# Performance work log

Hardware: AMD Instinct MI355X
Metric: run time of the kernel (lower is better)

The kernel has to match this reference:

```python
"""Two-layer hybrid decoder trunk with sandwich RMSNorm.

Layer 0 (even): one combined input projection feeds two parallel head groups,
  A = chunked gated DeltaNet (short causal conv on q/k/v, per-head decay, delta rule)
  B = S5-style complex-diagonal SSM (groups of 16 channels -> 64 complex states, ZOH,
      associative scan, Re(C x) + D u, GELU + half-GLU).
  Each group output is multiplied by its own SiLU gate path; outputs are concatenated
  and sent through one output projection.
Layer 1 (odd): short gated convolution mixer C, y = B * conv3(C * h), SiLU gate path,
  output projection.
Every sub-layer: x <- x + RMSNorm_post(mixer(RMSNorm_pre(x))).
Input x: (BATCH, SEQ, D_MODEL) float32. Output: (BATCH, SEQ, D_MODEL).
"""
import math
import jax
import jax.numpy as jnp
from jax import lax
import numpy as np

D_MODEL = 1024
BATCH = 2
SEQ = 8192
DEPTH = 2

N_EVEN = (DEPTH + 1) // 2
N_ODD = DEPTH // 2
RMS_EPS = 1e-6

GDN_HEADS = 8
GDN_DK = 128
GDN_DV = 128
GDN_CONV = 4
GDN_CHUNK = 64
GDN_QK = GDN_HEADS * GDN_DK
GDN_V = GDN_HEADS * GDN_DV

S5_WIDTH = D_MODEL
S5_GROUP = 16
S5_GROUPS = S5_WIDTH // S5_GROUP
S5_STATE = 64
S5_MIN_NEG = 1e-4

EVEN_SIZES = (2 * GDN_QK + GDN_V, GDN_V, GDN_HEADS, GDN_HEADS, S5_WIDTH, S5_WIDTH)
EVEN_PROJ = sum(EVEN_SIZES)
EVEN_MIX = GDN_V + S5_WIDTH

SC_WIDTH = 2 * D_MODEL
SC_CONV = 3


def rms_norm(x, w):
    xf = x.astype(jnp.float32)
    xf = xf * lax.rsqrt(jnp.mean(xf * xf, axis=-1, keepdims=True) + RMS_EPS)
    return (xf * w.astype(jnp.float32)).astype(x.dtype)


def l2_normalize(x):
    return x * lax.rsqrt(jnp.sum(x * x, axis=-1, keepdims=True) + RMS_EPS)


def causal_dwconv(x, w):
    k, c = w.shape
    return lax.conv_general_dilated(
        x, w[:, None, :], window_strides=(1,), padding=[(k - 1, 0)],
        dimension_numbers=("NWC", "WIO", "NWC"), feature_group_count=c)


def split_cols(t, sizes):
    idx = [int(i) for i in np.cumsum(sizes)[:-1]]
    return jnp.split(t, idx, axis=-1)


def gated_delta_rule_chunked(q, k, v, beta, g):
    """q,k: (B,S,H,Dk)  v: (B,S,H,Dv)  beta,g: (B,S,H) float32; g is log-decay (<=0).
    S_t = exp(g_t) S_{t-1} (I - beta_t k_t k_t^T) + beta_t k_t v_t^T,  o_t = S_t^T q_t."""
    bsz, s, h, dk = q.shape
    dv = v.shape[-1]
    c = GDN_CHUNK
    n = s // c

    def to_chunks(t):
        t = t.reshape((bsz, n, c, h) + t.shape[3:])
        return jnp.moveaxis(t, 3, 1)

    q, k, v, beta, g = (to_chunks(t) for t in (q, k, v, beta, g))
    gc = jnp.cumsum(g, axis=-1)
    causal = jnp.tril(jnp.ones((c, c), dtype=bool))
    strict = jnp.tril(jnp.ones((c, c), dtype=bool), -1)
    decay = jnp.exp(jnp.where(causal, gc[..., :, None] - gc[..., None, :], -jnp.inf))
    kb = k * beta[..., None]
    lower = jnp.where(strict, jnp.einsum("bhncd,bhnmd->bhncm", kb, k) * decay, 0.0)
    eye = jnp.eye(c, dtype=jnp.float32)
    rhs = jnp.concatenate([v * beta[..., None], kb * jnp.exp(gc)[..., None]], axis=-1)
    sol = lax.linalg.triangular_solve(lower + eye, rhs, left_side=True, lower=True,
                                      unit_diagonal=True)
    u_c, w_c = sol[..., :dv], sol[..., dv:]
    attn = jnp.einsum("bhncd,bhnmd->bhncm", q, k) * decay
    q_dec = q * jnp.exp(gc)[..., None]
    k_dec = k * jnp.exp(gc[..., -1:] - gc)[..., None]
    g_last = jnp.exp(gc[..., -1])

    def step(state, xs):
        q_n, a_n, u_n, w_n, k_n, gl_n = xs
        v_new = u_n - jnp.einsum("bhcd,bhde->bhce", w_n, state)
        o_n = (jnp.einsum("bhcd,bhde->bhce", q_n, state)
               + jnp.einsum("bhcm,bhme->bhce", a_n, v_new))
        state = state * gl_n[..., None, None] + jnp.einsum("bhcd,bhce->bhde", k_n, v_new)
        return state, o_n

    xs = tuple(jnp.moveaxis(t, 2, 0) for t in (q_dec, attn, u_c, w_c, k_dec, g_last))
    state0 = jnp.zeros((bsz, h, dk, dv), jnp.float32)
    _, o = lax.scan(step, state0, xs)
    return o.transpose(1, 0, 3, 2, 4).reshape(bsz, s, h, dv)


def _complex_affine_combine(e1, e2):
    a1r, a1i, b1r, b1i = e1
    a2r, a2i, b2r, b2i = e2
    return (a2r * a1r - a2i * a1i,
            a2r * a1i + a2i * a1r,
            a2r * b1r - a2i * b1i + b2r,
            a2r * b1i + a2i * b1r + b2i)


def s5_ssm(u, lam_re, lam_im, b_re, b_im, c_re, c_im, log_dt, d):
    """u: (B,S,W). Per group g: x_t = Abar x_{t-1} + Bbar u_t (complex, 64 states),
    y_t = Re(C x_t) + D u_t."""
    bsz, s, _ = u.shape
    f32 = jnp.float32
    uf = u.astype(f32).reshape(bsz, s, S5_GROUPS, S5_GROUP)
    lr = jnp.minimum(lam_re.astype(f32), -S5_MIN_NEG)
    li = lam_im.astype(f32)
    dt = jnp.exp(log_dt.astype(f32))[:, None]
    mag = jnp.exp(lr * dt)
    ab_re = mag * jnp.cos(li * dt)
    ab_im = mag * jnp.sin(li * dt)
    den = lr * lr + li * li
    nr, ni = ab_re - 1.0, ab_im
    f_re = (nr * lr + ni * li) / den
    f_im = (ni * lr - nr * li) / den
    br, bi = b_re.astype(f32), b_im.astype(f32)
    bb_re = f_re[..., None] * br - f_im[..., None] * bi
    bb_im = f_re[..., None] * bi + f_im[..., None] * br
    bu_re = jnp.einsum("bsgh,gph->bsgp", uf, bb_re)
    bu_im = jnp.einsum("bsgh,gph->bsgp", uf, bb_im)
    a_re = jnp.broadcast_to(ab_re, (1, s, S5_GROUPS, S5_STATE))
    a_im = jnp.broadcast_to(ab_im, (1, s, S5_GROUPS, S5_STATE))
    _, _, x_re, x_im = lax.associative_scan(
        _complex_affine_combine, (a_re, a_im, bu_re, bu_im), axis=1)
    y = (jnp.einsum("bsgp,ghp->bsgh", x_re, c_re.astype(f32))
         - jnp.einsum("bsgp,ghp->bsgh", x_im, c_im.astype(f32)))
    y = y.reshape(bsz, s, S5_WIDTH) + d.astype(f32) * u.astype(f32)
    return y.astype(u.dtype)


def even_mixer(h, w_in, conv_w, a_log, dt_bias, gdn_norm_w, lam_re, lam_im,
               b_re, b_im, c_re, c_im, log_dt, s5_d, w_glu, w_out):
    bsz, s, _ = h.shape
    f32 = jnp.float32
    proj = h @ w_in
    qkv, z_a, b_raw, a_raw, u, z_b = split_cols(proj, EVEN_SIZES)
    qkv = jax.nn.silu(causal_dwconv(qkv, conv_w))
    q, k, v = split_cols(qkv, (GDN_QK, GDN_QK, GDN_V))
    q = l2_normalize(q.astype(f32).reshape(bsz, s, GDN_HEADS, GDN_DK)) * (GDN_DK ** -0.5)
    k = l2_normalize(k.astype(f32).reshape(bsz, s, GDN_HEADS, GDN_DK))
    v = v.astype(f32).reshape(bsz, s, GDN_HEADS, GDN_DV)
    beta = jax.nn.sigmoid(b_raw.astype(f32))
    g = -jnp.exp(a_log.astype(f32)) * jax.nn.softplus(a_raw.astype(f32) + dt_bias.astype(f32))
    o = gated_delta_rule_chunked(q, k, v, beta, g)
    o = rms_norm(o, gdn_norm_w).reshape(bsz, s, GDN_V).astype(h.dtype)
    y_a = o * jax.nn.silu(z_a)
    y = jax.nn.gelu(s5_ssm(u, lam_re, lam_im, b_re, b_im, c_re, c_im, log_dt, s5_d))
    y = y * jax.nn.sigmoid(y @ w_glu)
    y_b = y * jax.nn.silu(z_b)
    return jnp.concatenate([y_a, y_b], axis=-1) @ w_out


def odd_mixer(h, w_in, conv_w, w_out):
    gb, gc, hv, z = split_cols(h @ w_in, (SC_WIDTH, SC_WIDTH, SC_WIDTH, SC_WIDTH))
    y = gb * causal_dwconv(gc * hv, conv_w)
    return (y * jax.nn.silu(z)) @ w_out


def setup_inputs(seed: int = 0) -> dict:
    key = jax.random.key(seed)
    ks = jax.random.split(key, 24)
    f32 = jnp.float32
    nrm = lambda k, shp, sc: jax.random.normal(k, shp, f32) * sc
    log_lo, log_hi = math.log(1e-3), math.log(1e-1)
    dt0 = jnp.exp(jax.random.uniform(ks[5], (N_EVEN, GDN_HEADS), f32, log_lo, log_hi))
    lam_im0 = jnp.pi * jnp.arange(S5_STATE, dtype=f32)
    return {
        "x": nrm(ks[0], (BATCH, SEQ, D_MODEL), 1.0),
        "norm_pre": 1.0 + nrm(ks[1], (DEPTH, D_MODEL), 0.02),
        "norm_post": 1.0 + nrm(ks[2], (DEPTH, D_MODEL), 0.02),
        "w_in_even": nrm(ks[3], (N_EVEN, D_MODEL, EVEN_PROJ), D_MODEL ** -0.5),
        "conv_qkv": nrm(ks[4], (N_EVEN, GDN_CONV, 2 * GDN_QK + GDN_V), GDN_CONV ** -0.5),
        "a_log": jnp.log(jax.random.uniform(ks[6], (N_EVEN, GDN_HEADS), f32, 1.0, 16.0)),
        "dt_bias": dt0 + jnp.log(-jnp.expm1(-dt0)),
        "gdn_norm_w": 1.0 + nrm(ks[7], (N_EVEN, GDN_DV), 0.02),
        "s5_lam_re": -0.5 + nrm(ks[8], (N_EVEN, S5_GROUPS, S5_STATE), 1e-3),
        "s5_lam_im": lam_im0 + nrm(ks[9], (N_EVEN, S5_GROUPS, S5_STATE), 1e-3),
        "s5_b_re": nrm(ks[10], (N_EVEN, S5_GROUPS, S5_STATE, S5_GROUP), (2 * S5_GROUP) ** -0.5),
        "s5_b_im": nrm(ks[11], (N_EVEN, S5_GROUPS, S5_STATE, S5_GROUP), (2 * S5_GROUP) ** -0.5),
        "s5_c_re": nrm(ks[12], (N_EVEN, S5_GROUPS, S5_GROUP, S5_STATE), S5_STATE ** -0.5),
        "s5_c_im": nrm(ks[13], (N_EVEN, S5_GROUPS, S5_GROUP, S5_STATE), S5_STATE ** -0.5),
        "s5_log_dt": jax.random.uniform(ks[14], (N_EVEN, S5_GROUPS), f32, log_lo, log_hi),
        "s5_d": nrm(ks[15], (N_EVEN, S5_WIDTH), 1.0),
        "w_glu": nrm(ks[16], (N_EVEN, S5_WIDTH, S5_WIDTH), S5_WIDTH ** -0.5),
        "w_out_even": nrm(ks[17], (N_EVEN, EVEN_MIX, D_MODEL), EVEN_MIX ** -0.5),
        "w_in_odd": nrm(ks[18], (N_ODD, D_MODEL, 4 * SC_WIDTH), D_MODEL ** -0.5),
        "conv_short": nrm(ks[19], (N_ODD, SC_CONV, SC_WIDTH), SC_CONV ** -0.5),
        "w_out_odd": nrm(ks[20], (N_ODD, SC_WIDTH, D_MODEL), SC_WIDTH ** -0.5),
    }


def reference(x, norm_pre, norm_post, w_in_even, conv_qkv, a_log, dt_bias, gdn_norm_w,
              s5_lam_re, s5_lam_im, s5_b_re, s5_b_im, s5_c_re, s5_c_im, s5_log_dt, s5_d,
              w_glu, w_out_even, w_in_odd, conv_short, w_out_odd):
    for layer in range(DEPTH):
        i = layer // 2
        h = rms_norm(x, norm_pre[layer])
        if layer % 2 == 0:
            y = even_mixer(h, w_in_even[i], conv_qkv[i], a_log[i], dt_bias[i], gdn_norm_w[i],
                           s5_lam_re[i], s5_lam_im[i], s5_b_re[i], s5_b_im[i],
                           s5_c_re[i], s5_c_im[i], s5_log_dt[i], s5_d[i],
                           w_glu[i], w_out_even[i])
        else:
            y = odd_mixer(h, w_in_odd[i], conv_short[i], w_out_odd[i])
        x = x + rms_norm(y, norm_post[layer]).astype(x.dtype)
    return x
```

## Files before the change

### kernel.hip

```cpp
#include <hip/hip_runtime.h>
#include <hip/hip_cooperative_groups.h>
#include <cstdio>
namespace cg = cooperative_groups;

#define LAS __attribute__((address_space(3)))
typedef unsigned short bf16_t;
typedef short bf16x8 __attribute__((ext_vector_type(8)));
typedef float f32x4 __attribute__((ext_vector_type(4)));
typedef float f32x16 __attribute__((ext_vector_type(16)));
typedef unsigned u32x4 __attribute__((ext_vector_type(4)));
typedef unsigned u32x2 __attribute__((ext_vector_type(2)));

constexpr int TOK = 16384, DM = 1024, SEQ = 8192;
constexpr int NP1 = 6400;
constexpr int NIT = 2048;

constexpr size_t OFF_WT1 = 0;
constexpr size_t OFF_WTG = OFF_WT1 + (size_t)NP1 * 1024 * 2;
constexpr size_t OFF_WTO0 = OFF_WTG + (size_t)1024 * 1024 * 2;
constexpr size_t OFF_WT2 = OFF_WTO0 + (size_t)1024 * 2048 * 2;
constexpr size_t OFF_WTO1 = OFF_WT2 + (size_t)8192 * 1024 * 2;
constexpr size_t OFF_H = OFF_WTO1 + (size_t)1024 * 2048 * 2;
constexpr size_t OFF_QKV = OFF_H + (size_t)TOK * 1024 * 2;
constexpr size_t OFF_UU = OFF_QKV + (size_t)TOK * 3072 * 2;
constexpr size_t OFF_WB = OFF_UU + (size_t)TOK * 1024 * 2;
constexpr size_t OFF_ATT = OFF_WB + (size_t)NIT * 8192 * 2;
constexpr size_t OFF_HALO = OFF_ATT + (size_t)NIT * 4096 * 2;
constexpr size_t OFF_BA = OFF_HALO + (size_t)256 * 3 * 3072 * 2;
constexpr size_t OFF_GL = OFF_BA + (size_t)TOK * 16 * 4;
constexpr size_t OFF_BAR = OFF_GL + (size_t)NIT * 4;
constexpr size_t WS_END = OFF_BAR + 16384;
constexpr size_t OFF_YMIX = OFF_QKV;
constexpr size_t OFF_P = OFF_QKV;
constexpr size_t OFF_Q = OFF_QKV + (size_t)TOK * 2048 * 2;
static_assert(OFF_Q + (size_t)TOK * 2048 * 2 <= OFF_WB, "Q overlaps live data");
static_assert(WS_END <= (size_t)256 * 1024 * 1024, "workspace too big");

constexpr int LDS_BYTES = 157696;

struct Prm {
    const float* in[21];
    float* out;
    unsigned char* ws;
    int ph_lo, ph_hi;
};

__device__ __forceinline__ float bf2f(bf16_t b) { return __uint_as_float(((unsigned)b) << 16); }
__device__ __forceinline__ bf16_t f2bf(float f) { unsigned u = __float_as_uint(f); u += 0x7FFFu + ((u >> 16) & 1u); return (bf16_t)(u >> 16); }
typedef __bf16 bf16v2_t __attribute__((ext_vector_type(2)));
typedef float f32x2_t __attribute__((ext_vector_type(2)));
__device__ __forceinline__ unsigned pk2(float lo, float hi) { const f32x2_t v = {lo, hi}; return __builtin_bit_cast(unsigned, __builtin_convertvector(v, bf16v2_t)); }
__device__ __forceinline__ float lo2f(unsigned u) { return __uint_as_float(u << 16); }
__device__ __forceinline__ float hi2f(unsigned u) { return __uint_as_float(u & 0xFFFF0000u); }
__device__ __forceinline__ float sigmoidf_(float x) { return 1.0f / (1.0f + __expf(-x)); }
__device__ __forceinline__ float siluf_(float x) { return x / (1.0f + __expf(-x)); }
__device__ __forceinline__ float wave_sum(float v) {
#pragma unroll
    for (int o = 32; o >= 1; o >>= 1) v += __shfl_xor(v, o);
    return v;
}
__device__ __forceinline__ u32x4 pack8(f32x4 a, f32x4 b) { u32x4 r; r.x = pk2(a[0], a[1]); r.y = pk2(a[2], a[3]); r.z = pk2(b[0], b[1]); r.w = pk2(b[2], b[3]); return r; }

namespace pg8 {
constexpr int BM = 256, BK = 64, HALF = 128, HTB = HALF * BK * 2, STAGE_BYTES = 8 * HTB, NXCD = 8, WGM = 8;
__device__ __forceinline__ int lds_byte(int r, int c) { const int st = (r >> 4) * 2 + (c >> 5), rr = r & 15, cc = c & 31, ob = rr * 64 + cc * 2; return st * 1024 + (ob ^ (((ob >> 9) & 1) << 5)); }
__device__ __forceinline__ void stage_rc(int b, int& R, int& C) { const int st = b / 1024, sb = b % 1024, swz = sb ^ (((sb >> 9) & 1) << 5); R = (st >> 1) * 16 + swz / 64; C = (st & 1) * 32 + (swz % 64) / 2; }
__device__ __forceinline__ int perm32(int rho) { const int n = rho >> 4, i = rho & 15; return 8 * (i >> 2) + 4 * n + (i & 3); }
struct Unit { int pm, pn; };
struct Gemm { const bf16_t* A; const bf16_t* Bt; int M, N, K; const bf16_t* A2; int lda, ks; };
struct StaticOrder {
    int nM, nN, nwg, G, c;
    __device__ void init(int M, int N, int G_, int c_) { nM = M / BM; nN = N / BM; nwg = nM * nN; G = G_; c = c_; }
    __device__ bool next(int i, Unit& u) const {
        const long L = (long)i * G + c; if (L >= nwg) return false;
        int wgid = (int)L; { const int q = nwg / NXCD, r = nwg % NXCD, xcd = wgid % NXCD, off = wgid / NXCD; wgid = (xcd < r ? xcd * (q + 1) : r * (q + 1) + (xcd - r) * q) + off; }
        const int nig = WGM * nN, gid = wgid / nig, fm = gid * WGM, gsz = (nM - fm) < WGM ? (nM - fm) : WGM;
        u.pm = fm + ((wgid % nig) % gsz); u.pn = (wgid % nig) / gsz; return true;
    }
};

template <class Epi>
__device__ __forceinline__ void gemm_phase(LAS unsigned char* lds, const Gemm g, const StaticOrder& S, const Epi& E) {
    const int tid = threadIdx.x, wid = __builtin_amdgcn_readfirstlane(tid >> 6), lane = tid & 63, wr = wid >> 2, wc = wid & 3, fr = lane & 15, fq = lane >> 4;
    const int K = g.K, nt = K / BK;
    unsigned voffA[2], voffB[2];
#pragma unroll
    for (int i = 0; i < 2; ++i) { int R, C; stage_rc(tid * 16 + i * 8192, R, C); const int Rb = Epi::PERM ? ((R & ~31) + perm32(R & 31)) : R;
        voffA[i] = (unsigned)(R * g.lda + C) * 2u; voffB[i] = (unsigned)(Rb * K + C) * 2u; }
    const size_t kstep = (size_t)(BK * 2);
    const size_t hstep = (size_t)HALF * K * 2;
    const size_t tstep = 2 * hstep;
    const size_t hstepA = (size_t)HALF * g.lda * 2, tstepA = 2 * hstepA;
    const int ks = g.ks; const ptrdiff_t a2off = (const char*)g.A2 - (const char*)g.A - (ptrdiff_t)ks * (ptrdiff_t)kstep;
    const unsigned ldsw = (unsigned)wid * 1024u;
    const int aoff = lds_byte(wr * 64 + fr, fq * 8), boff = lds_byte(wc * 32 + fr, fq * 8);
#define PG8_SA(b, h) (((b) * 2 + (h)) * HTB)
#define PG8_SB(b, h) ((4 + (b) * 2 + (h)) * HTB)
#define PG8_STAGE(bufoff, gbase, voff) do { _Pragma("unroll") for (int _i = 0; _i < 2; ++_i) \
        __builtin_amdgcn_global_load_lds((const unsigned*)((const char*)(gbase) + (voff)[_i]), (LAS unsigned*)(lds + (bufoff) + ldsw + _i * 8192), 16, 0, 0); } while (0)
#define PG8_LDA(dst, b, h) do { _Pragma("unroll") for (int m = 0; m < 4; ++m) _Pragma("unroll") for (int k = 0; k < 2; ++k) dst[m][k] = *(const LAS bf16x8*)(lds + PG8_SA(b, h) + aoff + m * 2048 + k * 1024); } while (0)
#define PG8_LDB(dst, b, h) do { _Pragma("unroll") for (int n = 0; n < 2; ++n) _Pragma("unroll") for (int k = 0; k < 2; ++k) dst[n][k] = *(const LAS bf16x8*)(lds + PG8_SB(b, h) + boff + n * 2048 + k * 1024); } while (0)
#define PG8_MMA(ai, bj, At, Bt) do { __builtin_amdgcn_s_setprio(1); _Pragma("unroll") for (int m = 0; m < 4; ++m) _Pragma("unroll") for (int n = 0; n < 2; ++n) _Pragma("unroll") for (int k = 0; k < 2; ++k) \
        acc[ai][bj][m][n] = __builtin_amdgcn_mfma_f32_16x16x32_bf16(Bt[n][k], At[m][k], acc[ai][bj][m][n], 0, 0, 0); __builtin_amdgcn_s_setprio(0); } while (0)
#define PG8_WAIT_V(n) asm volatile("s_waitcnt vmcnt(" #n ")" ::: "memory")
#define PG8_WAIT_L(n) asm volatile("s_waitcnt lgkmcnt(" #n ")" ::: "memory")
#define PG8_BAR __builtin_amdgcn_s_barrier()
#define PG8_SCHED __builtin_amdgcn_sched_barrier(0)
    Unit cur, nxt; int ui = 0;
    if (!S.next(0, cur)) return;
    f32x4 acc[2][2][4][2];
#pragma unroll
    for (int a = 0; a < 2; ++a)
#pragma unroll
        for (int b = 0; b < 2; ++b)
#pragma unroll
            for (int m = 0; m < 4; ++m)
#pragma unroll
                for (int n = 0; n < 2; ++n) acc[a][b][m][n] = (f32x4){0.f, 0.f, 0.f, 0.f};
    bf16x8 At[4][2], B0[2][2], B1[2][2];
    const char* cA = (const char*)g.A + (size_t)cur.pm * tstepA; const char* cB = (const char*)g.Bt + (size_t)cur.pn * tstep;
    PG8_STAGE(PG8_SB(0, 0), cB, voffB); PG8_STAGE(PG8_SA(0, 0), cA, voffA); PG8_STAGE(PG8_SB(0, 1), cB + hstep, voffB); PG8_STAGE(PG8_SA(0, 1), cA + hstepA, voffA);
    if (wr == 1) PG8_BAR;
    PG8_WAIT_V(4); PG8_BAR;
    PG8_STAGE(PG8_SB(1, 0), cB + kstep, voffB); PG8_STAGE(PG8_SA(1, 0), cA + kstep, voffA); PG8_STAGE(PG8_SB(1, 1), cB + hstep + kstep, voffB);
    PG8_WAIT_V(6); PG8_BAR;
    for (;;) {
        const bool has_next = S.next(ui + 1, nxt);
        const char* nA = has_next ? (const char*)g.A + (size_t)nxt.pm * tstepA : cA; const char* nB = has_next ? (const char*)g.Bt + (size_t)nxt.pn * tstep : cB;
        for (int t = 0; t < nt; t += 2) {
            const bool last = (t == nt - 2);
            const char* a1 = cA + (size_t)(t + 1) * kstep + ((t + 1) >= ks ? a2off : 0);
            const char* a2 = last ? nA : cA + (size_t)(t + 2) * kstep + ((t + 2) >= ks ? a2off : 0); const char* b2 = last ? nB : cB + (size_t)(t + 2) * kstep;
            const char* a3 = last ? nA + kstep : cA + (size_t)(t + 3) * kstep + ((t + 3) >= ks ? a2off : 0); const char* b3 = b2 + kstep;
            PG8_LDB(B0, 0, 0); PG8_SCHED; PG8_LDA(At, 0, 0); PG8_STAGE(PG8_SA(1, 1), a1 + hstepA, voffA);
            PG8_WAIT_L(8); PG8_BAR; PG8_WAIT_L(0); PG8_MMA(0, 0, At, B0); PG8_BAR; PG8_SCHED;
            PG8_LDB(B1, 0, 1); PG8_STAGE(PG8_SB(0, 0), b2, voffB);
            PG8_BAR; PG8_WAIT_L(0); PG8_MMA(0, 1, At, B1); PG8_BAR;
            PG8_LDA(At, 0, 1); PG8_STAGE(PG8_SA(0, 0), a2, voffA);
            PG8_BAR; PG8_WAIT_L(0); PG8_MMA(1, 0, At, B0); PG8_BAR; PG8_SCHED;
            PG8_STAGE(PG8_SB(0, 1), b2 + hstep, voffB);
            PG8_WAIT_V(6); PG8_BAR; PG8_MMA(1, 1, At, B1); PG8_BAR;
            PG8_LDB(B0, 1, 0); PG8_SCHED; PG8_LDA(At, 1, 0); PG8_STAGE(PG8_SA(0, 1), a2 + hstepA, voffA);
            PG8_WAIT_L(8); PG8_BAR; PG8_WAIT_L(0); PG8_MMA(0, 0, At, B0); PG8_BAR; PG8_SCHED;
            PG8_LDB(B1, 1, 1); PG8_STAGE(PG8_SB(1, 0), b3, voffB);
            PG8_BAR; PG8_WAIT_L(0); PG8_MMA(0, 1, At, B1); PG8_BAR;
            PG8_LDA(At, 1, 1); PG8_STAGE(PG8_SA(1, 0), a3, voffA);
            PG8_BAR; PG8_WAIT_L(0); PG8_MMA(1, 0, At, B0); PG8_BAR; PG8_SCHED;
            PG8_STAGE(PG8_SB(1, 1), b3 + hstep, voffB);
            PG8_WAIT_V(6); PG8_BAR; PG8_MMA(1, 1, At, B1); PG8_BAR;
        }
        E(acc, cur, wr, wc, fr, fq);
        if (!has_next) break;
#pragma unroll
        for (int a = 0; a < 2; ++a)
#pragma unroll
            for (int b = 0; b < 2; ++b)
#pragma unroll
                for (int m = 0; m < 4; ++m)
#pragma unroll
                    for (int n = 0; n < 2; ++n) acc[a][b][m][n] = (f32x4){0.f, 0.f, 0.f, 0.f};
        cur = nxt; cA = nA; cB = nB; ++ui;
    }
    PG8_WAIT_V(0);
    if (wr == 0) PG8_BAR;
    PG8_BAR;
#undef PG8_SA
#undef PG8_SB
#undef PG8_STAGE
#undef PG8_LDA
#undef PG8_LDB
#undef PG8_MMA
#undef PG8_WAIT_V
#undef PG8_WAIT_L
#undef PG8_BAR
#undef PG8_SCHED
}
}
using pg8::Unit;

struct Epi1 {
    static constexpr bool PERM = true;
    bf16_t* QKV; bf16_t* SZA; bf16_t* UU; bf16_t* SZB; float* BA; bf16_t* HALO;
    __device__ __forceinline__ void operator()(const f32x4 (&acc)[2][2][4][2], const Unit& u, int wr, int wc, int fr_, int fq_) const {
        int lane = (int)(threadIdx.x & 63); asm volatile("" : "+v"(lane));
        const int fr = lane & 15, fq = lane >> 4; (void)fr_; (void)fq_;
        const int row0 = u.pm * 256 + wr * 64 + fr, pn = u.pn;
#pragma unroll
        for (int ai = 0; ai < 2; ++ai)
#pragma unroll
            for (int m = 0; m < 4; ++m) {
                const size_t row = (size_t)(row0 + ai * 128 + m * 16);
#pragma unroll
                for (int bj = 0; bj < 2; ++bj) {
                    const int colt = 128 * bj + 32 * wc + 8 * fq;
                    f32x4 v0 = acc[ai][bj][m][0], v1 = acc[ai][bj][m][1];
                    if (pn < 12) {
                        const int c = pn * 256 + colt; const u32x4 pk = pack8(v0, v1);
                        *(u32x4*)(QKV + row * 3072 + c) = pk;
                        if (m == 3 && fr >= 13) *(u32x4*)(HALO + ((row >> 6) * 3 + (fr - 13)) * 3072 + c) = pk;
                    } else if (pn < 16) {
#pragma unroll
                        for (int e = 0; e < 4; ++e) { v0[e] = siluf_(v0[e]); v1[e] = siluf_(v1[e]); }
                        *(u32x4*)(SZA + row * 1024 + (pn - 12) * 256 + colt) = pack8(v0, v1);
                    } else if (pn < 20) {
                        *(u32x4*)(UU + row * 1024 + (pn - 16) * 256 + colt) = pack8(v0, v1);
                    } else if (pn < 24) {
#pragma unroll
                        for (int e = 0; e < 4; ++e) { v0[e] = siluf_(v0[e]); v1[e] = siluf_(v1[e]); }
                        *(u32x4*)(SZB + row * 1024 + (pn - 20) * 256 + colt) = pack8(v0, v1);
                    } else if (colt < 16) {
                        *(f32x4*)(BA + row * 16 + colt) = v0; *(f32x4*)(BA + row * 16 + colt + 4) = v1;
                    }
                }
            }
    }
};
struct EpiGlu {
    static constexpr bool PERM = true;
    const bf16_t* Y5; bf16_t* SZB;
    __device__ __forceinline__ void operator()(const f32x4 (&acc)[2][2][4][2], const Unit& u, int wr, int wc, int fr, int fq) const {
        const int row0 = u.pm * 256 + wr * 64 + fr;
#pragma unroll
        for (int ai = 0; ai < 2; ++ai)
#pragma unroll
            for (int m = 0; m < 4; ++m) {
                const size_t row = (size_t)(row0 + ai * 128 + m * 16);
// ... 175 lines not shown
    }
    for (int blk = 0; blk < 16; ++blk) {
        const size_t t0 = tok0 + (size_t)blk * 32;
        const bf16x8 ucur = ua;
        bf16_t ucuro[8];
        if (OUT) {
#pragma unroll
            for (int i = 0; i < 8; ++i) ucuro[i] = uo[i];
        }
        if (blk < 15) {
            ua = *(const bf16x8*)(UU + (t0 + 32 + n) * 1024 + 16 * g + 8 * hh);
            if (OUT) {
#pragma unroll
                for (int mt = 0; mt < 2; ++mt)
#pragma unroll
                    for (int j = 0; j < 4; ++j) uo[mt * 4 + j] = UU[(t0 + 32 + 16 * mt + 4 * fq + j) * 1024 + 16 * g + fr];
            }
        }
        f32x16 acc[4];
#pragma unroll
        for (int tl = 0; tl < 4; ++tl) {
            f32x16 z;
#pragma unroll
            for (int i = 0; i < 16; ++i) z[i] = 0.f;
            acc[tl] = __builtin_amdgcn_mfma_f32_32x32x16_bf16(ucur, C.BB[tl], z, 0, 0, 0);
        }
#pragma unroll
        for (int tp = 0; tp < 2; ++tp) {
            f32x16& re = acc[2 * tp]; f32x16& im = acc[2 * tp + 1];
            const float a1r = C.ar[tp][0], a1i = C.ai[tp][0];
#pragma unroll
            for (int q = 0; q < 4; ++q)
#pragma unroll
                for (int r = 1; r < 4; ++r) {
                    const float pr = re[4 * q + r - 1], pi = im[4 * q + r - 1];
                    re[4 * q + r] += a1r * pr - a1i * pi; im[4 * q + r] += a1r * pi + a1i * pr;
                }
            float cr = st[tp][0], ci = st[tp][1];
            const float a4r = C.ar[tp][3], a4i = C.ai[tp][3];
#pragma unroll
            for (int q = 0; q < 4; ++q) {
                const float tr = re[4 * q + 3] + a4r * cr - a4i * ci, ti = im[4 * q + 3] + a4r * ci + a4i * cr;
                const float o0r = bcast_lo(tr), o0i = bcast_lo(ti);
                const float xr = hh ? o0r : cr, xi = hh ? o0i : ci;
                if (OUT) {
#pragma unroll
                    for (int r = 0; r < 4; ++r) { const float kr = C.ar[tp][r], ki = C.ai[tp][r];
                        re[4 * q + r] += kr * xr - ki * xi; im[4 * q + r] += kr * xi + ki * xr; }
                } else {
                    re[4 * q + 3] += a4r * xr - a4i * xi; im[4 * q + 3] += a4r * xi + a4i * xr;
                }
                cr = bcast_hi(re[4 * q + 3]); ci = bcast_hi(im[4 * q + 3]);
            }
            st[tp][0] = cr; st[tp][1] = ci;
        }
        if (OUT) {
            asm volatile("s_waitcnt lgkmcnt(0)" ::: "memory");
#pragma unroll
            for (int tp = 0; tp < 2; ++tp)
#pragma unroll
                for (int i = 0; i < 16; ++i) {
                    const int t = 8 * (i >> 2) + 4 * hh + (i & 3);
                    *(unsigned*)(sX + t * 136 + 2 * (n + 32 * tp)) = pk2(acc[2 * tp][i], acc[2 * tp + 1][i]);
                }
            asm volatile("s_waitcnt lgkmcnt(0)" ::: "memory");
            __builtin_amdgcn_wave_barrier();
#pragma unroll
            for (int mt = 0; mt < 2; ++mt) {
                f32x4 y = (f32x4){0.f, 0.f, 0.f, 0.f};
#pragma unroll
                for (int ks = 0; ks < 4; ++ks) {
                    const bf16x8 xa = *(const bf16x8*)(sX + (16 * mt + fr) * 136 + 32 * ks + 8 * fq);
                    y = __builtin_amdgcn_mfma_f32_16x16x32_bf16(xa, C.CC[ks], y, 0, 0, 0);
                }
#pragma unroll
                for (int j = 0; j < 4; ++j) {
                    float v = y[j] + C.dco * bf2f(ucuro[mt * 4 + j]);
                    const float inner = 0.7978845608028654f * (v + 0.044715f * v * v * v);
                    v = v / (1.0f + __expf(-2.0f * inner));
                    UU[(t0 + 16 * mt + 4 * fq + j) * 1024 + 16 * g + fr] = f2bf(v);
                }
            }
            asm volatile("s_waitcnt lgkmcnt(0)" ::: "memory");
            __builtin_amdgcn_wave_barrier();
        }
    }
}

__device__ __forceinline__ void phase_s5(const Prm& p, unsigned char* lds, int bg) {
    const int b = bg >> 6, g = bg & 63;
    const int tid = threadIdx.x, wv = tid >> 6, lane = tid & 63, n = lane & 31, hh = lane >> 5, fr = lane & 15, fq = lane >> 4;
    bf16_t* sX = (bf16_t*)(lds + wv * 8704);
    float* sXE = (float*)(lds + 8 * 8704);
    bf16_t* UU = (bf16_t*)(p.ws + OFF_UU);
    const float* lam_re = p.in[8]; const float* lam_im = p.in[9]; const float* b_re = p.in[10]; const float* b_im = p.in[11];
    const float* c_re = p.in[12]; const float* c_im = p.in[13];
    S5C C;
    const double dt = exp_d((double)p.in[14][g]);
    float fre[2], fim[2];
#pragma unroll
    for (int tp = 0; tp < 2; ++tp) {
        const int pp = n + 32 * tp;
        const double lr = (double)fminf(lam_re[g * 64 + pp], -1e-4f), li = (double)lam_im[g * 64 + pp];
#pragma unroll
        for (int k = 0; k < 4; ++k) { double sn, cs; sincos_d(li * dt * (k + 1), sn, cs); const double mag = exp_d(lr * dt * (k + 1)); C.ar[tp][k] = (float)(mag * cs); C.ai[tp][k] = (float)(mag * sn); }
        { double sn, cs; sincos_d(li * dt * 512.0, sn, cs); const double mag = exp_d(lr * dt * 512.0); C.a512r[tp] = (float)(mag * cs); C.a512i[tp] = (float)(mag * sn); }
        double sn, cs; sincos_d(li * dt, sn, cs);
        const double mag = exp_d(lr * dt), abr = mag * cs, abi = mag * sn;
        const double den = lr * lr + li * li, nr = abr - 1.0, ni = abi;
        fre[tp] = (float)((nr * lr + ni * li) / den); fim[tp] = (float)((ni * lr - nr * li) / den);
    }
#pragma unroll
    for (int tl = 0; tl < 4; ++tl) {
        const int tp = tl >> 1, ri = tl & 1, pp = n + 32 * tp;
#pragma unroll
        for (int j = 0; j < 8; ++j) {
            const int ch = 8 * hh + j;
            const float br = b_re[(g * 64 + pp) * 16 + ch], bi = b_im[(g * 64 + pp) * 16 + ch];
            const float v = ri == 0 ? fre[tp] * br - fim[tp] * bi : fre[tp] * bi + fim[tp] * br;
            C.BB[tl][j] = (short)f2bf(v);
        }
    }
#pragma unroll
    for (int ks = 0; ks < 4; ++ks)
#pragma unroll
        for (int j = 0; j < 8; ++j) {
            const int k = 32 * ks + 8 * fq + j, pp = k >> 1, ri = k & 1;
            const float v = ri == 0 ? c_re[(g * 16 + fr) * 64 + pp] : -c_im[(g * 16 + fr) * 64 + pp];
            C.CC[ks][j] = (short)f2bf(v);
        }
    C.dco = p.in[15][16 * g + fr];
    for (int rd = 0; rd < 2; ++rd) {
        const int chunk = wv + 8 * rd;
        float st[2][2] = {{0.f, 0.f}, {0.f, 0.f}};
        s5_chunk<false>(C, UU, b, g, chunk, st, sX, lane);
        if (hh == 0) {
#pragma unroll
            for (int tp = 0; tp < 2; ++tp) { sXE[(chunk * 64 + n + 32 * tp) * 2 + 0] = st[tp][0]; sXE[(chunk * 64 + n + 32 * tp) * 2 + 1] = st[tp][1]; }
        }
    }
    __syncthreads();
    for (int rd = 0; rd < 2; ++rd) {
        const int chunk = wv + 8 * rd;
        float st[2][2] = {{0.f, 0.f}, {0.f, 0.f}};
        for (int c2 = 0; c2 < chunk; ++c2) {
#pragma unroll
            for (int tp = 0; tp < 2; ++tp) {
                const float er = sXE[(c2 * 64 + n + 32 * tp) * 2 + 0], ei = sXE[(c2 * 64 + n + 32 * tp) * 2 + 1];
                const float nr = C.a512r[tp] * st[tp][0] - C.a512i[tp] * st[tp][1] + er, ni = C.a512r[tp] * st[tp][1] + C.a512i[tp] * st[tp][0] + ei;
                st[tp][0] = nr; st[tp][1] = ni;
            }
        }
        s5_chunk<true>(C, UU, b, g, chunk, st, sX, lane);
    }
    __syncthreads();
}

__device__ __forceinline__ void phase_gdn_prep(const Prm& p, unsigned char* lds, int it0, int nrounds) {
    const int tid0 = threadIdx.x, hb = tid0 >> 8;
    unsigned char* base = lds + hb * 76800;
    bf16_t* sQ = (bf16_t*)base;
    bf16_t* sK = (bf16_t*)(base + 17408);
    bf16_t* sV = (bf16_t*)(base + 2 * 17408);
    float* sL = (float*)(base + 3 * 17408);
    float* sBeta = (float*)(base + 4 * 17408);
    float* sGc = sBeta + 64; float* sEg = sGc + 64; float* sBE = sEg + 64;
    float* sCW = sBE + 64;
    bf16_t* QKV = (bf16_t*)(p.ws + OFF_QKV); const bf16_t* HALO = (const bf16_t*)(p.ws + OFF_HALO);
    const float* BA = (const float*)(p.ws + OFF_BA); float* GL = (float*)(p.ws + OFF_GL);
    bf16_t* WB = (bf16_t*)(p.ws + OFF_WB); bf16_t* ATT = (bf16_t*)(p.ws + OFF_ATT);
    const float* convw = p.in[4];
    for (int rd = 0; rd < nrounds; ++rd) {
        int tid = tid0; asm volatile("" : "+v"(tid));
        const int ht = tid & 255, hw = (tid >> 6) & 3, lane = tid & 63, fr = lane & 15, fq = lane >> 4;
        const int it = it0 + rd * 2 + hb;
        const int b = it >> 10, h = (it >> 7) & 7, nc = it & 127;
        const size_t tokb = (size_t)b * SEQ + (size_t)nc * 64;
#pragma unroll
        for (int i = 0; i < 6; ++i) { const int idx = ht + 256 * i, s3 = idx >> 9, tap = (idx >> 7) & 3, ch = idx & 127; sCW[idx] = convw[tap * 3072 + s3 * 1024 + h * 128 + ch]; }
        __syncthreads();
        {
            const int t0 = (ht >> 4) * 4, cgp = ht & 15;
#pragma unroll 1
            for (int s = 0; s < 3; ++s) {
                const int col = s * 1024 + h * 128 + cgp * 8;
                u32x4 xr[7];
#pragma unroll
                for (int i = 0; i < 7; ++i) {
                    const int tt = t0 - 3 + i;
                    xr[i] = (u32x4){0u, 0u, 0u, 0u};
                    if (tt >= 0) xr[i] = *(const u32x4*)(QKV + (tokb + tt) * 3072 + col);
                    else if (nc > 0) xr[i] = *(const u32x4*)(HALO + ((size_t)(b * 128 + nc - 1) * 3 + (3 + tt)) * 3072 + col);
                }
                f32x4 w0[4], w1[4];
#pragma unroll
                for (int j = 0; j < 4; ++j) { w0[j] = *(const f32x4*)(sCW + s * 512 + j * 128 + cgp * 8); w1[j] = *(const f32x4*)(sCW + s * 512 + j * 128 + cgp * 8 + 4); }
                float o[4][8], ss[4];
#pragma unroll
                for (int tk = 0; tk < 4; ++tk) {
                    float a[8];
#pragma unroll
                    for (int e = 0; e < 8; ++e) a[e] = 0.f;
#pragma unroll
                    for (int j = 0; j < 4; ++j) {
                        const u32x4 xv = xr[tk + j];
                        a[0] += w0[j][0] * lo2f(xv.x); a[1] += w0[j][1] * hi2f(xv.x); a[2] += w0[j][2] * lo2f(xv.y); a[3] += w0[j][3] * hi2f(xv.y);
                        a[4] += w1[j][0] * lo2f(xv.z); a[5] += w1[j][1] * hi2f(xv.z); a[6] += w1[j][2] * lo2f(xv.w); a[7] += w1[j][3] * hi2f(xv.w);
                    }
                    float acc2 = 0.f;
#pragma unroll
                    for (int e = 0; e < 8; ++e) { const float v = siluf_(a[e]); o[tk][e] = v; acc2 += v * v; }
                    ss[tk] = acc2;
                }
                bf16_t* dst = (s == 0 ? sQ : (s == 1 ? sK : sV)) + t0 * 136 + cgp * 8;
#pragma unroll
                for (int tk = 0; tk < 4; ++tk) {
                    float sc = 1.0f;
                    if (s < 2) { float q = ss[tk]; q += __shfl_xor(q, 1); q += __shfl_xor(q, 2); q += __shfl_xor(q, 4); q += __shfl_xor(q, 8); sc = rsqrtf(q + 1e-6f) * (s == 0 ? 0.08838834764831845f : 1.0f); }
                    u32x4 pk;
                    pk.x = pk2(o[tk][0] * sc, o[tk][1] * sc); pk.y = pk2(o[tk][2] * sc, o[tk][3] * sc); pk.z = pk2(o[tk][4] * sc, o[tk][5] * sc); pk.w = pk2(o[tk][6] * sc, o[tk][7] * sc);
                    *(u32x4*)(dst + tk * 136) = pk;
                }
            }
        }
        if (hw == 0) {
            const size_t tg = tokb + lane;
            const float braw = BA[tg * 16 + h], araw = BA[tg * 16 + 8 + h];
            const float beta = 1.0f / (1.0f + expf(-braw));
            const float xx = araw + p.in[6][h];
            const float sp = xx > 20.f ? xx : log1pf(expf(xx));
            float gg = -expf(p.in[5][h]) * sp;
#pragma unroll
            for (int off = 1; off < 64; off <<= 1) { const float o = __shfl_up(gg, off); if (lane >= off) gg += o; }
            sBeta[lane] = beta; sGc[lane] = gg; sEg[lane] = expf(gg); sBE[lane] = beta * expf(gg);
            if (lane == 63) GL[it] = expf(gg);
        }
        __syncthreads();
        {
            bf16x8 aK[4], aQ[4];
#pragma unroll
            for (int ks = 0; ks < 4; ++ks) { aK[ks] = *(const bf16x8*)(sK + (16 * hw + fr) * 136 + 32 * ks + 8 * fq); aQ[ks] = *(const bf16x8*)(sQ + (16 * hw + fr) * 136 + 32 * ks + 8 * fq); }
#pragma unroll
            for (int nt = 0; nt < 4; ++nt) {
                f32x4 kk = (f32x4){0.f, 0.f, 0.f, 0.f}, qk = (f32x4){0.f, 0.f, 0.f, 0.f};
#pragma unroll
                for (int ks = 0; ks < 4; ++ks) {
                    const bf16x8 bK = *(const bf16x8*)(sK + (16 * nt + fr) * 136 + 32 * ks + 8 * fq);
                    kk = __builtin_amdgcn_mfma_f32_16x16x32_bf16(aK[ks], bK, kk, 0, 0, 0);
                    qk = __builtin_amdgcn_mfma_f32_16x16x32_bf16(aQ[ks], bK, qk, 0, 0, 0);
                }
                const int mcol = 16 * nt + fr; const float gm = sGc[mcol];
#pragma unroll
                for (int j = 0; j < 4; ++j) {
                    const int c = 16 * hw + 4 * fq + j;
                    const float dec = __expf(fminf(sGc[c] - gm, 0.f));
                    sL[c * 68 + mcol] = (mcol < c) ? kk[j] * sBeta[c] * dec : 0.f;
                    ATT[(size_t)it * 4096 + c * 64 + mcol] = f2bf((mcol <= c) ? qk[j] * dec : 0.f);
                }
            }
        }
        __syncthreads();
        {
            f32x2_t xv[32];
#define X_(i) (xv[(i) >> 1][(i) & 1])
            const bool isU = ht < 128; const int jc = ht & 127;
            const bf16_t* src = isU ? sV : sK;
            const float* fac = isU ? sBeta : sBE;
#pragma unroll
            for (int cb = 0; cb < 16; ++cb) {
                f32x2_t a2[4];
#pragma unroll
                for (int r = 0; r < 4; ++r) { a2[r].x = bf2f(src[(4 * cb + r) * 136 + jc]) * fac[4 * cb + r]; a2[r].y = 0.f; }
                const f32x4 d1 = *(const f32x4*)(sL + (4 * cb + 1) * 68 + 4 * cb), d2 = *(const f32x4*)(sL + (4 * cb + 2) * 68 + 4 * cb), d3 = *(const f32x4*)(sL + (4 * cb + 3) * 68 + 4 * cb);
                const int nb = (cb + 1) / 2;
                f32x4 lb[2][4][2];
#define SOLVE_LOAD(mb_, buf_) do { _Pragma("unroll") for (int q = 0; q < 2; ++q) _Pragma("unroll") for (int r = 0; r < 4; ++r) \
                    if (2 * (mb_) + q < cb) lb[buf_][r][q] = *(const f32x4*)(sL + (4 * cb + r) * 68 + 4 * (2 * (mb_) + q)); } while (0)
                if (nb > 0) SOLVE_LOAD(0, 0);
#pragma unroll
                for (int mb = 0; mb < nb; ++mb) {
                    if (mb + 1 < nb) SOLVE_LOAD(mb + 1, (mb + 1) & 1);
                    __builtin_amdgcn_sched_barrier(0);
#pragma unroll
                    for (int q = 0; q < 2; ++q)
#pragma unroll
                        for (int r = 0; r < 4; ++r)
                            if (2 * mb + q < cb) { const f32x4 l = lb[mb & 1][r][q]; const int m2 = 2 * (2 * mb + q);
                                a2[r] -= (f32x2_t){l[0], l[1]} * xv[m2]; a2[r] -= (f32x2_t){l[2], l[3]} * xv[m2 + 1]; }
                    __builtin_amdgcn_sched_barrier(0);
                }
#undef SOLVE_LOAD
                const float a0 = a2[0].x + a2[0].y, a1 = a2[1].x + a2[1].y, a2s = a2[2].x + a2[2].y, a3 = a2[3].x + a2[3].y;
                const float y0 = a0, y1 = a1 - d1[0] * y0, y2 = a2s - d2[0] * y0 - d2[1] * y1, y3 = a3 - d3[0] * y0 - d3[1] * y1 - d3[2] * y2;
                xv[2 * cb] = (f32x2_t){y0, y1}; xv[2 * cb + 1] = (f32x2_t){y2, y3};
            }
            if (isU) {
                const int w8 = jc >> 4, nn = jc & 15;
#pragma unroll
                for (int rq = 0; rq < 4; ++rq)
#pragma unroll
                    for (int pc = 0; pc < 2; ++pc) {
                        const int c0 = 32 * pc + 8 * rq;
                        u32x4 o; o.x = pk2(X_(c0 + 0), X_(c0 + 1)); o.y = pk2(X_(c0 + 2), X_(c0 + 3)); o.z = pk2(X_(c0 + 4), X_(c0 + 5)); o.w = pk2(X_(c0 + 6), X_(c0 + 7));
                        const int L = ((w8 * 2 + pc) * 64 + rq * 16 + nn) * 8;
                        *(u32x4*)(QKV + (tokb + (L >> 7)) * 3072 + 2048 + h * 128 + (L & 127)) = o;
                    }
// ... 187 lines not shown
#pragma unroll
        for (int j = 0; j < 8; ++j)
            r[j] = pk2(o[2 * j] * rstd * gw[16 * w + 2 * j] * lo2f(zz[j]), o[2 * j + 1] * rstd * gw[16 * w + 2 * j + 1] * hi2f(zz[j]));
        *(u32x4*)(SZA + tok * 1024 + h * 128 + 16 * w) = (u32x4){r[0], r[1], r[2], r[3]};
        *(u32x4*)(SZA + tok * 1024 + h * 128 + 16 * w + 8) = (u32x4){r[4], r[5], r[6], r[7]};
        __syncthreads();
    }
}
__device__ __forceinline__ void phase_conv3(const Prm& p) {
    const bf16_t* P = (const bf16_t*)(p.ws + OFF_P); bf16_t* Q = (bf16_t*)(p.ws + OFF_Q); const float* cw = p.in[19];
    const int nth = gridDim.x * 512;
    for (int idx = blockIdx.x * 512 + threadIdx.x; idx < (TOK / 4) * 256; idx += nth) {
        const int t0 = (idx >> 8) * 4, c8 = (idx & 255) * 8;
        const bool first = (t0 & (SEQ - 1)) == 0;
        u32x4 pr[6], qr[4];
#pragma unroll
        for (int i = 0; i < 6; ++i) pr[i] = (i < 2 && first) ? (u32x4){0u, 0u, 0u, 0u} : *(const u32x4*)(P + (size_t)(t0 - 2 + i) * 2048 + c8);
#pragma unroll
        for (int i = 0; i < 4; ++i) qr[i] = *(const u32x4*)(Q + (size_t)(t0 + i) * 2048 + c8);
        float w0[8], w1[8], w2[8];
#pragma unroll
        for (int e = 0; e < 8; ++e) { w0[e] = cw[c8 + e]; w1[e] = cw[2048 + c8 + e]; w2[e] = cw[4096 + c8 + e]; }
#pragma unroll
        for (int i = 0; i < 4; ++i) {
            const unsigned pa[4] = {pr[i + 2].x, pr[i + 2].y, pr[i + 2].z, pr[i + 2].w}, pb[4] = {pr[i + 1].x, pr[i + 1].y, pr[i + 1].z, pr[i + 1].w}, pc[4] = {pr[i].x, pr[i].y, pr[i].z, pr[i].w};
            const unsigned qa[4] = {qr[i].x, qr[i].y, qr[i].z, qr[i].w};
            unsigned o[4];
#pragma unroll
            for (int e = 0; e < 4; ++e)
                o[e] = pk2(lo2f(qa[e]) * (w0[2 * e] * lo2f(pc[e]) + w1[2 * e] * lo2f(pb[e]) + w2[2 * e] * lo2f(pa[e])),
                           hi2f(qa[e]) * (w0[2 * e + 1] * hi2f(pc[e]) + w1[2 * e + 1] * hi2f(pb[e]) + w2[2 * e + 1] * hi2f(pa[e])));
            *(u32x4*)(Q + (size_t)(t0 + i) * 2048 + c8) = (u32x4){o[0], o[1], o[2], o[3]};
        }
    }
}

#define XB_TMO      128
#define XB_XCNT(j)  (256  + 64 * (j))
#define XB_XSUB(j)  (1280 + 64 * (j))
#define XB_XGEN(j)  (2304 + 64 * (j))
#define XB_TOP      3328
#define XB_TOPGEN   3392
#define XCD_BAR_WORDS 3456
#define XB_SPIN_CAP (1u << 18)

__device__ __forceinline__ unsigned xb_ld(unsigned* p)              { return __hip_atomic_load(p, __ATOMIC_RELAXED, __HIP_MEMORY_SCOPE_AGENT); }
__device__ __forceinline__ unsigned xb_add(unsigned* p, unsigned v) { return __hip_atomic_fetch_add(p, v, __ATOMIC_RELAXED, __HIP_MEMORY_SCOPE_AGENT); }
__device__ __forceinline__ unsigned xb_xcc_id() { return (unsigned)__builtin_amdgcn_s_getreg((3 << 11) | 20) & 0xFu; }
#define XB_SPIN(cond, bar) do { unsigned _sp = 0; while (cond) { __builtin_amdgcn_s_sleep(1); \
    if ((++_sp & 255u) == 0u) { if (xb_ld(&(bar)[XB_TMO])) break; if (_sp > XB_SPIN_CAP) { atomicAdd(&(bar)[XB_TMO], 1u); break; } } } } while (0)

struct XcdBarrier {
    unsigned* bar; unsigned x;
    volatile LAS unsigned* st;
};

__device__ __forceinline__ XcdBarrier xcd_barrier_post(unsigned* bar, volatile LAS unsigned* st) {
    XcdBarrier b; b.bar = bar; b.x = xb_xcc_id(); b.st = st;
    if (threadIdx.x == 0) (void)xb_add(&bar[XB_XCNT(b.x)], 1u);
    return b;
}
__device__ __forceinline__ void xcd_barrier_complete(unsigned* bar, unsigned x, unsigned& nloc, unsigned& nx) {
    const unsigned G = gridDim.x * gridDim.y * gridDim.z;
    unsigned sum, cnt, mine, sp = 0u;
    for (;;) {
        sum = 0u; cnt = 0u; mine = 0u;
#pragma unroll
        for (unsigned j = 0; j < 16; ++j) { const unsigned c = xb_ld(&bar[XB_XCNT(j)]); sum += c; cnt += (c > 0u) ? 1u : 0u; mine = (j == x) ? c : mine; }
        if (sum == G) break;
        __builtin_amdgcn_s_sleep(1);
        if ((++sp & 255u) == 0u) { if (xb_ld(&bar[XB_TMO])) break; if (sp > XB_SPIN_CAP) { atomicAdd(&bar[XB_TMO], 1u); break; } }
    }
    nloc = mine > 0u ? mine : 1u; nx = cnt > 0u ? cnt : 1u;
}

__device__ __forceinline__ void xcd_barrier(const XcdBarrier& b) {
    asm volatile("s_waitcnt vmcnt(0)" ::: "memory");
    __syncthreads();
    if (threadIdx.x == 0) {
        unsigned* bar = b.bar;
        __builtin_amdgcn_s_waitcnt(0);
        unsigned nloc = b.st[0], nx = b.st[1];
        if (nloc == 0u) { xcd_barrier_complete(bar, b.x, nloc, nx); b.st[0] = nloc; b.st[1] = nx; }
        const unsigned old = xb_add(&bar[XB_XSUB(b.x)], 1u);
        const unsigned gen = old / nloc;
        if (old + 1u == (gen + 1u) * nloc) {
            __builtin_amdgcn_fence(__ATOMIC_RELEASE, "agent");
            asm volatile("s_waitcnt vmcnt(0)" ::: "memory");
            const unsigned og = xb_add(&bar[XB_TOP], 1u);
            const unsigned tg = og / nx;
            if (og + 1u == (tg + 1u) * nx) xb_add(&bar[XB_TOPGEN], 1u);
            else XB_SPIN(xb_ld(&bar[XB_TOPGEN]) == tg, bar);
            __builtin_amdgcn_fence(__ATOMIC_ACQUIRE, "agent");
            xb_add(&bar[XB_XGEN(b.x)], 1u);
            asm volatile("s_waitcnt vmcnt(0)" ::: "memory");
        } else {
            XB_SPIN(xb_ld(&bar[XB_XGEN(b.x)]) == gen, bar);
            __builtin_amdgcn_fence(__ATOMIC_ACQUIRE, "agent");
            asm volatile("s_waitcnt vmcnt(0)" ::: "memory");
        }
    }
    __syncthreads();
}

constexpr int NPHASE = 11;
#define REP_GEMM 1
#define REP_SYNC 1
#define REP_SCAN 1
#define SCAN_PROBE 1
#define REP_P0 1
#ifndef PHM
#define PHM 0x7FF
#endif
__global__ void __launch_bounds__(512, 2) mega(Prm p) {
    extern __shared__ __attribute__((aligned(16))) unsigned char shm[];
    LAS unsigned char* lds3 = (LAS unsigned char*)shm;
    unsigned char* ws = p.ws;
    volatile LAS unsigned* xst = (volatile LAS unsigned*)(lds3 + LDS_BYTES);
    if (threadIdx.x == 0) { xst[0] = 0u; xst[1] = 0u; }
    __syncthreads();
    XcdBarrier xb{};
    const bool multi = (p.ph_hi - p.ph_lo) > 1;
    if (multi) xb = xcd_barrier_post((unsigned*)(ws + OFF_BAR), xst);
    if (p.ph_lo < 0) cg::this_grid().sync();
#define PH_BEGIN(i) if (((PHM >> (i)) & 1) && p.ph_lo <= (i) && (i) < p.ph_hi) { if ((i) > p.ph_lo) { xcd_barrier(xb); if (REP_SYNC > 1) xcd_barrier(xb); } pg8::StaticOrder S; (void)S;
#define PH_END }
    PH_BEGIN(0)
        for (int rep = 0; rep < REP_P0; ++rep) {
        phase_convert(p, shm, 0, 1856, gridDim.x, blockIdx.x);
        phase_rmsnorm_x(p.in[0], p.in[1], (bf16_t*)(ws + OFF_H)); __syncthreads(); }
    PH_END
    PH_BEGIN(1)
        pg8::Gemm g{(const bf16_t*)(ws + OFF_H), (const bf16_t*)(ws + OFF_WT1), TOK, NP1, 1024, (const bf16_t*)(ws + OFF_H), 1024, 64};
        Epi1 E{(bf16_t*)(ws + OFF_QKV), (bf16_t*)p.out, (bf16_t*)(ws + OFF_UU), (bf16_t*)p.out + (size_t)TOK * 1024, (float*)(ws + OFF_BA), (bf16_t*)(ws + OFF_HALO)};
        S.init(TOK, NP1, gridDim.x, blockIdx.x); for (int rep = 0; rep < REP_GEMM; ++rep) { pg8::gemm_phase(lds3, g, S, E); __syncthreads(); }
    PH_END
    PH_BEGIN(2)
        {
            unsigned* ctr = (unsigned*)(ws + OFF_BAR) + 3600;
            volatile LAS unsigned* sIt = xst + 2;
            for (;;) {
                if (threadIdx.x == 0) sIt[0] = __hip_atomic_fetch_add(ctr, 2u, __ATOMIC_RELAXED, __HIP_MEMORY_SCOPE_AGENT);
                __syncthreads();
                const unsigned it0 = sIt[0];
                __syncthreads();
                if (it0 >= (unsigned)NIT) break;
                phase_gdn_prep(p, shm, (int)it0, 1);
            }
        }
    PH_END
    PH_BEGIN(3)
        if (blockIdx.x < 64) phase_gdn_scan(p, lds3, blockIdx.x);
        else {
            const int ob = blockIdx.x - 64, nob = gridDim.x - 64;
            if (ob < 128) phase_s5(p, shm, ob);
            {
                unsigned* cnt = (unsigned*)(ws + OFF_BAR) + 3700;
                asm volatile("s_waitcnt vmcnt(0)" ::: "memory");
                __syncthreads();
                if (threadIdx.x == 0) {
                    __builtin_amdgcn_fence(__ATOMIC_RELEASE, "agent");
                    asm volatile("s_waitcnt vmcnt(0)" ::: "memory");
                    __hip_atomic_fetch_add(cnt, 1u, __ATOMIC_RELAXED, __HIP_MEMORY_SCOPE_AGENT);
                    unsigned sp = 0;
                    while (__hip_atomic_load(cnt, __ATOMIC_RELAXED, __HIP_MEMORY_SCOPE_AGENT) < (unsigned)nob) { __builtin_amdgcn_s_sleep(2); if (++sp > (1u << 22)) break; }
                    __builtin_amdgcn_fence(__ATOMIC_ACQUIRE, "agent");
                    asm volatile("s_waitcnt vmcnt(0)" ::: "memory");
                }
                __syncthreads();
            }
            pg8::Gemm g{(const bf16_t*)(ws + OFF_UU), (const bf16_t*)(ws + OFF_WTG), TOK, 1024, 1024, (const bf16_t*)(ws + OFF_UU), 1024, 64};
            EpiGlu E{(const bf16_t*)(ws + OFF_UU), (bf16_t*)p.out + (size_t)TOK * 1024};
            S.init(TOK, 1024, nob, ob); pg8::gemm_phase(lds3, g, S, E);
            __syncthreads();
            if (ob >= 64) phase_convert(p, shm, 1856, 4928, nob - 64, ob - 64);
        }
    PH_END
    PH_BEGIN(4)
        phase_ya(p, shm);
    PH_END
    PH_BEGIN(5)
        pg8::Gemm g{(const bf16_t*)p.out, (const bf16_t*)(ws + OFF_WTO0), TOK, 1024, 2048, (const bf16_t*)p.out + (size_t)TOK * 1024, 1024, 16};
        EpiB16 E{(bf16_t*)(ws + OFF_QKV)};
        S.init(TOK, 1024, gridDim.x, blockIdx.x); for (int rep = 0; rep < REP_GEMM; ++rep) { pg8::gemm_phase(lds3, g, S, E); __syncthreads(); }
    PH_END
    PH_BEGIN(6)
        phase_post<true>(p.in[0], (const bf16_t*)(ws + OFF_QKV), p.in[2], p.out, p.in[1] + 1024, (bf16_t*)(ws + OFF_H));
    PH_END
    PH_BEGIN(7)
        pg8::Gemm g{(const bf16_t*)(ws + OFF_H), (const bf16_t*)(ws + OFF_WT2), TOK, 8192, 1024, (const bf16_t*)(ws + OFF_H), 1024, 64};
        Epi2 E{(bf16_t*)(ws + OFF_P), (bf16_t*)(ws + OFF_Q)};
        S.init(TOK, 8192, gridDim.x, blockIdx.x); for (int rep = 0; rep < REP_GEMM; ++rep) { pg8::gemm_phase(lds3, g, S, E); __syncthreads(); }
    PH_END
    PH_BEGIN(8)
        phase_conv3(p);
    PH_END
    PH_BEGIN(9)
        pg8::Gemm g{(const bf16_t*)(ws + OFF_Q), (const bf16_t*)(ws + OFF_WTO1), TOK, 1024, 2048, (const bf16_t*)(ws + OFF_Q), 2048, 64};
        EpiB16 E{(bf16_t*)(ws + OFF_P)};
        S.init(TOK, 1024, gridDim.x, blockIdx.x); for (int rep = 0; rep < REP_GEMM; ++rep) { pg8::gemm_phase(lds3, g, S, E); __syncthreads(); }
    PH_END
    PH_BEGIN(10)
        phase_post<false>(p.out, (const bf16_t*)(ws + OFF_P), p.in[2] + 1024, p.out, nullptr, nullptr);
    PH_END
}

#ifndef N_LAUNCH_MODE
#define N_LAUNCH_MODE 1
#endif

extern "C" void kernel_launch(void* const* d_in, const int* in_sizes, int n_in, void* d_out, int out_size, void* d_ws, size_t ws_size, hipStream_t stream) {
    static int ready = 0;
    if (!ready) {
        if (n_in != 21 || ws_size < WS_END || out_size != TOK * DM) { fprintf(stderr, "kernel_launch: unexpected shapes (n_in %d ws %zu out %d)\n", n_in, ws_size, out_size); ready = -1; return; }
        if (hipFuncSetAttribute((const void*)mega, hipFuncAttributeMaxDynamicSharedMemorySize, LDS_BYTES + 16) != hipSuccess) { fprintf(stderr, "kernel_launch: hipFuncSetAttribute failed\n"); ready = -1; return; }
        ready = 1;
    }
    if (ready < 0) return;
    Prm p{};
    for (int i = 0; i < 21; ++i) p.in[i] = (const float*)d_in[i];
    p.out = (float*)d_out; p.ws = (unsigned char*)d_ws;
#if N_LAUNCH_MODE == 1
    p.ph_lo = 0; p.ph_hi = NPHASE;
    void* args[] = {&p};
    if (hipMemsetAsync((unsigned char*)d_ws + OFF_BAR, 0, 16384, stream) != hipSuccess) { fprintf(stderr, "memset failed\n"); return; }
    hipError_t e = hipLaunchCooperativeKernel((const void*)mega, dim3(256), dim3(512), args, LDS_BYTES + 16, stream);
    if (e != hipSuccess) fprintf(stderr, "cooperative launch failed: %s\n", hipGetErrorString(e));
#else
    for (int ph = 0; ph < NPHASE; ++ph) {
        p.ph_lo = ph; p.ph_hi = ph + 1;
        hipLaunchKernelGGL(mega, dim3(256), dim3(512), LDS_BYTES + 16, stream, p);
    }
#endif
}
```

Measured before the change: 1.183 ms.

## Overlap S5 GLU GEMM with scan via half-sequence readiness counter

Instead of all non-GDN blocks waiting for the whole S5 scan before starting the GLU GEMM, S5 blocks now signal a second counter after finishing their first-half chunks. The 64 extra blocks do part of the convert work, wait only on that half-readiness counter, then run first-half GEMM tiles from an explicit tile list, then finish the convert work. S5 blocks handle the second-half tiles after the full barrier. This aims to hide the S5 scan latency behind GEMM and convert work, at the cost of an uneven static tile assignment and extra atomic synchronisation.

```diff
diff --git a/kernel.hip b/kernel.hip
--- a/kernel.hip
+++ b/kernel.hip
@@ -70,8 +70,11 @@
 struct Gemm { const bf16_t* A; const bf16_t* Bt; int M, N, K; const bf16_t* A2; int lda, ks; };
 struct StaticOrder {
     int nM, nN, nwg, G, c;
-    __device__ void init(int M, int N, int G_, int c_) { nM = M / BM; nN = N / BM; nwg = nM * nN; G = G_; c = c_; }
+    int lmode, lbase, lcount, lhalf;
+    __device__ void init(int M, int N, int G_, int c_) { nM = M / BM; nN = N / BM; nwg = nM * nN; G = G_; c = c_; lmode = 0; lbase = 0; lcount = 0; lhalf = 0; }
+    __device__ void init_list(int base, int count, int half) { nM = 64; nN = 4; nwg = 256; G = 1; c = 0; lmode = 1; lbase = base; lcount = count; lhalf = half; }
     __device__ bool next(int i, Unit& u) const {
+        if (lmode) { if (i >= lcount) return false; const int j = lbase + i, bb = j >> 6, r = j & 63; u.pm = 32 * bb + 16 * lhalf + (r >> 2); u.pn = r & 3; return true; }
         const long L = (long)i * G + c; if (L >= nwg) return false;
         int wgid = (int)L; { const int q = nwg / NXCD, r = nwg % NXCD, xcd = wgid % NXCD, off = wgid / NXCD; wgid = (xcd < r ? xcd * (q + 1) : r * (q + 1) + (xcd - r) * q) + off; }
         const int nig = WGM * nN, gid = wgid / nig, fm = gid * WGM, gsz = (nM - fm) < WGM ? (nM - fm) : WGM;
@@ -553,6 +556,12 @@
             }
         }
         s5_chunk<true>(C, UU, b, g, chunk, st, sX, lane);
+        if (rd == 0) {
+            asm volatile("s_waitcnt vmcnt(0)" ::: "memory");
+            __syncthreads();
+            if (threadIdx.x == 0) { __builtin_amdgcn_fence(__ATOMIC_RELEASE, "agent"); asm volatile("s_waitcnt vmcnt(0)" ::: "memory");
+                __hip_atomic_fetch_add((unsigned*)(p.ws + OFF_BAR) + 3900, 1u, __ATOMIC_RELAXED, __HIP_MEMORY_SCOPE_AGENT); }
+        }
     }
     __syncthreads();
 }
@@ -1046,28 +1055,40 @@
     PH_BEGIN(3)
         if (blockIdx.x < 64) phase_gdn_scan(p, lds3, blockIdx.x);
         else {
-            const int ob = blockIdx.x - 64, nob = gridDim.x - 64;
-            if (ob < 128) phase_s5(p, shm, ob);
-            {
-                unsigned* cnt = (unsigned*)(ws + OFF_BAR) + 3700;
+            const int ob = blockIdx.x - 64;
+            pg8::Gemm g{(const bf16_t*)(ws + OFF_UU), (const bf16_t*)(ws + OFF_WTG), TOK, 1024, 1024, (const bf16_t*)(ws + OFF_UU), 1024, 64};
+            EpiGlu E{(const bf16_t*)(ws + OFF_UU), (bf16_t*)p.out + (size_t)TOK * 1024};
+            unsigned* cw = (unsigned*)(ws + OFF_BAR);
+            if (ob < 128) {
+                phase_s5(p, shm, ob);
                 asm volatile("s_waitcnt vmcnt(0)" ::: "memory");
                 __syncthreads();
                 if (threadIdx.x == 0) {
                     __builtin_amdgcn_fence(__ATOMIC_RELEASE, "agent");
                     asm volatile("s_waitcnt vmcnt(0)" ::: "memory");
-                    __hip_atomic_fetch_add(cnt, 1u, __ATOMIC_RELAXED, __HIP_MEMORY_SCOPE_AGENT);
+                    __hip_atomic_fetch_add(cw + 3700, 1u, __ATOMIC_RELAXED, __HIP_MEMORY_SCOPE_AGENT);
                     unsigned sp = 0;
-                    while (__hip_atomic_load(cnt, __ATOMIC_RELAXED, __HIP_MEMORY_SCOPE_AGENT) < (unsigned)nob) { __builtin_amdgcn_s_sleep(2); if (++sp > (1u << 22)) break; }
+                    while (__hip_atomic_load(cw + 3700, __ATOMIC_RELAXED, __HIP_MEMORY_SCOPE_AGENT) < 128u) { __builtin_amdgcn_s_sleep(2); if (++sp > (1u << 22)) break; }
                     __builtin_amdgcn_fence(__ATOMIC_ACQUIRE, "agent");
                     asm volatile("s_waitcnt vmcnt(0)" ::: "memory");
                 }
                 __syncthreads();
-            }
-            pg8::Gemm g{(const bf16_t*)(ws + OFF_UU), (const bf16_t*)(ws + OFF_WTG), TOK, 1024, 1024, (const bf16_t*)(ws + OFF_UU), 1024, 64};
-            EpiGlu E{(const bf16_t*)(ws + OFF_UU), (bf16_t*)p.out + (size_t)TOK * 1024};
-            S.init(TOK, 1024, nob, ob); pg8::gemm_phase(lds3, g, S, E);
-            __syncthreads();
-            if (ob >= 64) phase_convert(p, shm, 1856, 4928, nob - 64, ob - 64);
+                S.init_list(ob, 1, 1); pg8::gemm_phase(lds3, g, S, E);
+            } else {
+                const int e = ob - 128;
+                phase_convert(p, shm, 1856, 1856 + 2304, 64, e);
+                __syncthreads();
+                if (threadIdx.x == 0) {
+                    unsigned sp = 0;
+                    while (__hip_atomic_load(cw + 3900, __ATOMIC_RELAXED, __HIP_MEMORY_SCOPE_AGENT) < 128u) { __builtin_amdgcn_s_sleep(2); if (++sp > (1u << 22)) break; }
+                    __builtin_amdgcn_fence(__ATOMIC_ACQUIRE, "agent");
+                    asm volatile("s_waitcnt vmcnt(0)" ::: "memory");
+                }
+                __syncthreads();
+                S.init_list(2 * e, 2, 0); pg8::gemm_phase(lds3, g, S, E);
+                __syncthreads();
+                phase_convert(p, shm, 1856 + 2304, 4928, 64, e);
+            }
         }
     PH_END
     PH_BEGIN(4)
```

Measured after the change: 1.176 ms. About the same (-0.5%).
